# Kernel tuning notes

Measured on AMD Instinct MI355X. Metric: run time of the kernel, lower is better.

The kernel has to match this reference:

```python
"""Two-layer interleaved hybrid streaming-encoder trunk (chunk-causal, CHUNK = 64).

Layer i uses token mixer (i mod 2): layer 0 = multi-scale retention (RetNet,
chunkwise-recurrent form), layer 1 = Mamba-2 SSD mixer (grouped B/C, causal
depthwise conv, SiLU gate, chunked scan). Every layer is followed by a dense
squared-ReLU MLP. Every sub-layer uses sandwich RMSNorm:
    h = h + RMSNorm_post(sublayer(RMSNorm_pre(h))).

Inputs : x (BATCH, SEQ, D_MODEL) float32 plus per-layer parameters (stacked on a
         leading layer axis per parameter family).
Output : (BATCH, SEQ, D_MODEL).
"""
import math
import jax, jax.numpy as jnp
from jax import lax

D_MODEL = 2048
BATCH = 2
SEQ = 8192
DEPTH = 2

CHUNK = 64
N_MIXERS = 2
N_RET_LAYERS = (DEPTH + 1) // 2
N_SSD_LAYERS = DEPTH // 2
RMS_EPS = 1e-6

RET_HEAD_DK = 256
RET_HEADS = D_MODEL // RET_HEAD_DK
RET_QK = RET_HEADS * RET_HEAD_DK
RET_HEAD_DV = 2 * RET_HEAD_DK
RET_V = RET_HEADS * RET_HEAD_DV
RET_IN = 2 * RET_QK + 2 * RET_V
ROPE_BASE = 10000.0
GN_EPS = 1e-5

SSD_EXPAND = 2
SSD_D_INNER = SSD_EXPAND * D_MODEL
SSD_HEADDIM = 64
SSD_HEADS = SSD_D_INNER // SSD_HEADDIM
SSD_GROUPS = 8
SSD_HEADS_PER_GROUP = SSD_HEADS // SSD_GROUPS
SSD_STATE = 128
SSD_CONV_W = 4
SSD_CONV_DIM = SSD_D_INNER + 2 * SSD_GROUPS * SSD_STATE
SSD_IN = SSD_D_INNER + SSD_CONV_DIM + SSD_HEADS
SSD_NORM_GROUPS = SSD_GROUPS

D_FF = 4 * D_MODEL


def rms_norm(x, w):
    xf = x.astype(jnp.float32)
    y = xf * lax.rsqrt(jnp.mean(xf * xf, axis=-1, keepdims=True) + RMS_EPS)
    return (y * w.astype(jnp.float32)).astype(x.dtype)


def to_chunks(t):
    b, s = t.shape[:2]
    return jnp.moveaxis(t.reshape(b, s // CHUNK, CHUNK, *t.shape[2:]), 1, 0)


def from_chunks(t):
    t = jnp.moveaxis(t, 0, 1)
    return t.reshape(t.shape[0], t.shape[1] * t.shape[2], *t.shape[3:])


def rotary(t, pos):
    half = t.shape[-1] // 2
    inv_freq = ROPE_BASE ** (-jnp.arange(half, dtype=jnp.float32) / half)
    ang = pos.astype(jnp.float32)[:, None] * inv_freq[None, :]
    cos = jnp.cos(ang)[None, :, None, :]
    sin = jnp.sin(ang)[None, :, None, :]
    t1, t2 = t[..., :half], t[..., half:]
    return jnp.concatenate([t1 * cos - t2 * sin, t1 * sin + t2 * cos], axis=-1)


def retention_mixer(u, w_in, gn_w, w_out):
    """Multi-scale retention, chunkwise-recurrent, chunk-causal.
    Within a chunk: decay gamma^|n-m| (whole chunk visible); across chunks the
    standard RetNet recurrence R_i = gamma^B R_{i-1} + K^T (V * zeta)."""
    b, s, _ = u.shape
    f32 = jnp.float32
    proj = u @ w_in
    q, k, v, g = jnp.split(proj, [RET_QK, 2 * RET_QK, 2 * RET_QK + RET_V], axis=-1)
    pos = jnp.arange(s)
    q = rotary(q.astype(f32).reshape(b, s, RET_HEADS, RET_HEAD_DK), pos)
    k = rotary(k.astype(f32).reshape(b, s, RET_HEADS, RET_HEAD_DK), pos) * (RET_HEAD_DK ** -0.5)
    v = v.astype(f32).reshape(b, s, RET_HEADS, RET_HEAD_DV)

    log_gamma = jnp.log1p(-jnp.exp2(-5.0 - jnp.arange(RET_HEADS, dtype=f32)))
    idx = jnp.arange(CHUNK, dtype=f32)
    dist = jnp.abs(idx[:, None] - idx[None, :])
    dmat = jnp.exp(dist[None] * log_gamma[:, None, None])
    xi = jnp.exp((idx[:, None] + 1.0) * log_gamma[None, :])
    zeta = jnp.exp((CHUNK - 1.0 - idx)[:, None] * log_gamma[None, :])
    chunk_decay = jnp.exp(CHUNK * log_gamma)

    def step(state, inp):
        qc, kc, vc = inp
        scores = jnp.einsum('blhd,bmhd->bhlm', qc, kc) * dmat[None]
        inner = jnp.einsum('bhlm,bmhv->blhv', scores, vc)
        cross = jnp.einsum('blhd,bhdv->blhv', qc, state) * xi[None, :, :, None]
        state = state * chunk_decay[None, :, None, None] + jnp.einsum(
            'bmhd,bmhv->bhdv', kc * zeta[None, :, :, None], vc)
        return state, inner + cross

    state0 = jnp.zeros((b, RET_HEADS, RET_HEAD_DK, RET_HEAD_DV), f32)
    _, o = lax.scan(step, state0, (to_chunks(q), to_chunks(k), to_chunks(v)))
    o = from_chunks(o)
    mu = jnp.mean(o, axis=-1, keepdims=True)
    var = jnp.mean(jnp.square(o - mu), axis=-1, keepdims=True)
    o = ((o - mu) * lax.rsqrt(var + GN_EPS)).reshape(b, s, RET_V) * gn_w.astype(f32)
    y = jax.nn.silu(g.astype(f32)) * o
    return y.astype(u.dtype) @ w_out


def causal_depthwise_conv(t, w, bias):
    s = t.shape[1]
    width = w.shape[0]
    tp = jnp.pad(t, ((0, 0), (width - 1, 0), (0, 0)))
    out = bias[None, None, :]
    for tap in range(width):
        out = out + tp[:, tap:tap + s, :] * w[tap][None, None, :]
    return out


def ssd_mixer(u, w_in, conv_w, conv_b, dt_bias, a_log, d_skip, norm_w, w_out):
    """Mamba-2 SSD mixer with grouped B/C, chunked scan over CHUNK-frame chunks."""
    b, s, _ = u.shape
    f32 = jnp.float32
    G, R, P, N = SSD_GROUPS, SSD_HEADS_PER_GROUP, SSD_HEADDIM, SSD_STATE
    proj = u @ w_in
    z, xbc, dt = jnp.split(proj, [SSD_D_INNER, SSD_D_INNER + SSD_CONV_DIM], axis=-1)
    xbc = jax.nn.silu(causal_depthwise_conv(xbc, conv_w, conv_b))
    xs, bm, cm = jnp.split(xbc, [SSD_D_INNER, SSD_D_INNER + G * N], axis=-1)
    xs = xs.astype(f32).reshape(b, s, G, R, P)
    bm = bm.astype(f32).reshape(b, s, G, N)
    cm = cm.astype(f32).reshape(b, s, G, N)
    dt = jax.nn.softplus(dt.astype(f32) + dt_bias.astype(f32)).reshape(b, s, G, R)
    a = -jnp.exp(a_log.astype(f32)).reshape(G, R)
    da = dt * a[None, None]
    xdt = xs * dt[..., None]
    tril = jnp.tril(jnp.ones((CHUNK, CHUNK), dtype=bool))

    def step(state, inp):
        xc, ac, bc, cc = inp
        acum = jnp.cumsum(ac, axis=1)
        seg = acum[:, :, None] - acum[:, None, :]
        lmat = jnp.exp(jnp.where(tril[None, :, :, None, None], seg, -jnp.inf))
        cb = jnp.einsum('blgn,bsgn->blsg', cc, bc)
        y_diag = jnp.einsum('blsgr,bsgrp->blgrp', cb[..., None] * lmat, xc)
        y_off = jnp.einsum('blgn,bgrpn->blgrp', cc, state) * jnp.exp(acum)[..., None]
        decay_to_end = jnp.exp(acum[:, -1:] - acum)
        state = state * jnp.exp(acum[:, -1])[..., None, None] + jnp.einsum(
            'bsgn,bsgrp->bgrpn', bc, xc * decay_to_end[..., None])
        return state, y_diag + y_off

    state0 = jnp.zeros((b, G, R, P, N), f32)
    _, ys = lax.scan(step, state0, (to_chunks(xdt), to_chunks(da), to_chunks(bm), to_chunks(cm)))
    y = from_chunks(ys) + d_skip.astype(f32).reshape(G, R)[None, None, :, :, None] * xs
    y = y.reshape(b, s, SSD_D_INNER) * jax.nn.silu(z.astype(f32))
    yg = y.reshape(b, s, SSD_NORM_GROUPS, SSD_D_INNER // SSD_NORM_GROUPS)
    yg = yg * lax.rsqrt(jnp.mean(yg * yg, axis=-1, keepdims=True) + RMS_EPS)
    y = yg.reshape(b, s, SSD_D_INNER) * norm_w.astype(f32)
    return y.astype(u.dtype) @ w_out


def sq_relu_mlp(u, w_up, w_down):
    h = jax.nn.relu(u @ w_up)
    return (h * h) @ w_down


def setup_inputs(seed: int = 0) -> dict:
    key = jax.random.key(seed)
    ks = jax.random.split(key, 20)
    f32 = jnp.float32

    def nrm(k, shape, scale):
        return jax.random.normal(k, shape, f32) * scale

    def gain(k, shape):
        return 1.0 + 0.05 * jax.random.normal(k, shape, f32)

    x = jax.random.normal(ks[0], (BATCH, SEQ, D_MODEL), f32)
    norm_mix_pre = gain(ks[1], (DEPTH, D_MODEL))
    norm_mix_post = gain(ks[2], (DEPTH, D_MODEL))
    norm_ffn_pre = gain(ks[3], (DEPTH, D_MODEL))
    norm_ffn_post = gain(ks[4], (DEPTH, D_MODEL))

    ret_w_in = nrm(ks[5], (N_RET_LAYERS, D_MODEL, RET_IN), D_MODEL ** -0.5)
    ret_gn_w = gain(ks[6], (N_RET_LAYERS, RET_V))
    ret_w_out = nrm(ks[7], (N_RET_LAYERS, RET_V, D_MODEL), RET_V ** -0.5)

    ssd_w_in = nrm(ks[8], (N_SSD_LAYERS, D_MODEL, SSD_IN), D_MODEL ** -0.5)
    ssd_conv_w = nrm(ks[9], (N_SSD_LAYERS, SSD_CONV_W, SSD_CONV_DIM), SSD_CONV_W ** -0.5)
    ssd_conv_b = nrm(ks[10], (N_SSD_LAYERS, SSD_CONV_DIM), 0.02)
    dt0 = jnp.exp(jax.random.uniform(ks[11], (N_SSD_LAYERS, SSD_HEADS), f32,
                                     math.log(1e-3), math.log(1e-1)))
    ssd_dt_bias = dt0 + jnp.log(-jnp.expm1(-dt0))
    ssd_a_log = jnp.log(jax.random.uniform(ks[12], (N_SSD_LAYERS, SSD_HEADS), f32, 1.0, 16.0))
    ssd_d = gain(ks[13], (N_SSD_LAYERS, SSD_HEADS))
    ssd_norm_w = gain(ks[14], (N_SSD_LAYERS, SSD_D_INNER))
    ssd_w_out = nrm(ks[15], (N_SSD_LAYERS, SSD_D_INNER, D_MODEL), SSD_D_INNER ** -0.5)

    mlp_w_up = nrm(ks[16], (DEPTH, D_MODEL, D_FF), D_MODEL ** -0.5)
    mlp_w_down = nrm(ks[17], (DEPTH, D_FF, D_MODEL), D_FF ** -0.5)

    return {"x": x,
            "norm_mix_pre": norm_mix_pre, "norm_mix_post": norm_mix_post,
            "norm_ffn_pre": norm_ffn_pre, "norm_ffn_post": norm_ffn_post,
            "ret_w_in": ret_w_in, "ret_gn_w": ret_gn_w, "ret_w_out": ret_w_out,
            "ssd_w_in": ssd_w_in, "ssd_conv_w": ssd_conv_w, "ssd_conv_b": ssd_conv_b,
            "ssd_dt_bias": ssd_dt_bias, "ssd_a_log": ssd_a_log, "ssd_d": ssd_d,
            "ssd_norm_w": ssd_norm_w, "ssd_w_out": ssd_w_out,
            "mlp_w_up": mlp_w_up, "mlp_w_down": mlp_w_down}


def reference(x, norm_mix_pre, norm_mix_post, norm_ffn_pre, norm_ffn_post,
              ret_w_in, ret_gn_w, ret_w_out,
              ssd_w_in, ssd_conv_w, ssd_conv_b, ssd_dt_bias, ssd_a_log, ssd_d,
              ssd_norm_w, ssd_w_out, mlp_w_up, mlp_w_down):
    h = x
    for i in range(DEPTH):
        j = i // N_MIXERS
        u = rms_norm(h, norm_mix_pre[i])
        if i % N_MIXERS == 0:
            m = retention_mixer(u, ret_w_in[j], ret_gn_w[j], ret_w_out[j])
        else:
            m = ssd_mixer(u, ssd_w_in[j], ssd_conv_w[j], ssd_conv_b[j], ssd_dt_bias[j],
                          ssd_a_log[j], ssd_d[j], ssd_norm_w[j], ssd_w_out[j])
        h = h + rms_norm(m, norm_mix_post[i])
        u = rms_norm(h, norm_ffn_pre[i])
        h = h + rms_norm(sq_relu_mlp(u, mlp_w_up[i], mlp_w_down[i]), norm_ffn_post[i])
    return h
```

## Files before the change

kernel.hip:

```cpp
#include <hip/hip_runtime.h>
#include <hip/hip_cooperative_groups.h>
#include <cstdio>
namespace cg = cooperative_groups;

#define LAS __attribute__((address_space(3)))
typedef unsigned short bf16_t;
typedef short bf16x8 __attribute__((ext_vector_type(8)));
typedef short s16x4 __attribute__((ext_vector_type(4)));
typedef float f32x4 __attribute__((ext_vector_type(4)));
typedef float f32x2 __attribute__((ext_vector_type(2)));
typedef unsigned u32x4 __attribute__((ext_vector_type(4)));
typedef unsigned u32x2 __attribute__((ext_vector_type(2)));

constexpr int T = 16384, DM = 2048, SEQ = 8192;
constexpr int RIN = 12288;
constexpr int SIN = 10304, SINP = 10496;
constexpr int DFF = 8192;
constexpr int NTHREADS = 512;
constexpr int LDS_BYTES = 131072;

constexpr size_t OFF_WA = 0;
constexpr size_t OFF_WB = 50331648;
constexpr size_t OFF_ACT = OFF_WB + 33554432;
constexpr size_t ACT_BYTES = 402653184;
constexpr size_t HID_BYTES = 268435456;
constexpr size_t OFF_R2 = OFF_ACT + ACT_BYTES;
constexpr size_t R2_BYTES = 134217728;
constexpr size_t OFF_ROT = OFF_R2 + 67108864;
constexpr size_t OFF_HALO = OFF_R2 + 67108864;
constexpr size_t OFF_DTV = OFF_R2 + 67108864 + 16777216;
constexpr size_t WS_END = OFF_R2 + R2_BYTES;

__device__ __forceinline__ unsigned f2bf(float f) { unsigned u = __float_as_uint(f); return (u + 0x7fffu + ((u >> 16) & 1u)) >> 16; }
__device__ __forceinline__ unsigned pk2(float lo, float hi) { return f2bf(lo) | (f2bf(hi) << 16); }
__device__ __forceinline__ float bflo(unsigned w) { return __uint_as_float(w << 16); }
__device__ __forceinline__ float bfhi(unsigned w) { return __uint_as_float(w & 0xffff0000u); }
__device__ __forceinline__ float bf2f(bf16_t b) { return __uint_as_float(((unsigned)b) << 16); }
__device__ __forceinline__ unsigned cvt_pk_bf16(float lo, float hi) { unsigned r; asm volatile("v_cvt_pk_bf16_f32 %0, %1, %2" : "=v"(r) : "v"(lo), "v"(hi)); return r; }
__device__ __forceinline__ float wave_sum(float v) {
#pragma unroll
    for (int o = 32; o >= 1; o >>= 1) v += __shfl_xor(v, o);
    return v;
}
__device__ __forceinline__ int otid() { int t = threadIdx.x; asm volatile("" : "+v"(t)); return t; }
__device__ __forceinline__ float silu(float x) { return x / (1.0f + __expf(-x)); }

__device__ __forceinline__ bf16x8 tr_frag(LAS unsigned char* img, int rs, int kbase, int n0, int lane) {
    const int g = lane >> 4, q = (lane & 15) >> 2, p = lane & 3;
    LAS unsigned char* a0 = img + (kbase + 8 * g + q) * rs + (n0 + 4 * p) * 2;
    s16x4 a = __builtin_amdgcn_ds_read_tr16_b64_v4i16((LAS s16x4*)a0);
    s16x4 b = __builtin_amdgcn_ds_read_tr16_b64_v4i16((LAS s16x4*)(a0 + 4 * rs));
    bf16x8 r = {a[0], a[1], a[2], a[3], b[0], b[1], b[2], b[3]};
    return r;
}

namespace pg8 {
constexpr int BM = 256, BK = 64, HALF = 128, HTB = HALF * BK * 2, STAGE_BYTES = 8 * HTB, NXCD = 8, WGM = 8;
__device__ __forceinline__ int lds_byte(int r, int c) { const int st = (r >> 4) * 2 + (c >> 5), rr = r & 15, cc = c & 31, ob = rr * 64 + cc * 2; return st * 1024 + (ob ^ (((ob >> 9) & 1) << 5)); }
__device__ __forceinline__ void stage_rc(int b, int& R, int& C) { const int st = b / 1024, sb = b % 1024, swz = sb ^ (((sb >> 9) & 1) << 5); R = (st >> 1) * 16 + swz / 64; C = (st & 1) * 32 + (swz % 64) / 2; }
__device__ __forceinline__ int perm32(int rho) { const int n = rho >> 4, i = rho & 15; return 8 * (i >> 2) + 4 * n + (i & 3); }
struct Unit { int pm, pn; };
struct Gemm { const bf16_t* A; const bf16_t* Bt; int M, N, K, lda; int kind; void* out; int ldc; const float* rot; };
struct StaticOrder {
    int nM, nN, nwg, G, c;
    __device__ void init(int M, int N, int G_, int c_) { nM = M / BM; nN = N / BM; nwg = nM * nN; G = G_; c = c_; }
    __device__ bool next(int i, Unit& u) const {
        const long L = (long)i * G + c; if (L >= nwg) return false;
        int wgid = (int)L; { const int q = nwg / NXCD, r = nwg % NXCD, xcd = wgid % NXCD, off = wgid / NXCD; wgid = (xcd < r ? xcd * (q + 1) : r * (q + 1) + (xcd - r) * q) + off; }
        const int nig = WGM * nN, gid = wgid / nig, fm = gid * WGM, gsz = (nM - fm) < WGM ? (nM - fm) : WGM;
        u.pm = fm + ((wgid % nig) % gsz); u.pn = (wgid % nig) / gsz; return true;
    }
};

template <int KIND> __device__ __forceinline__ void epilogue(const Gemm& g, const f32x4 (&acc)[2][2][4][2], const Unit& u, int wr, int wc, int fr, int fq) {
    if constexpr (KIND == 0) {
        float* C = (float*)g.out; const int ldc = g.ldc;
        const int row0 = u.pm * BM + wr * 64 + fr, col0 = u.pn * BM + wc * 32 + 4 * fq;
#pragma unroll
        for (int ai = 0; ai < 2; ++ai)
#pragma unroll
            for (int m = 0; m < 4; ++m) { float* rowp = C + (size_t)(row0 + ai * HALF + m * 16) * ldc + col0;
#pragma unroll
                for (int bj = 0; bj < 2; ++bj)
#pragma unroll
                    for (int n = 0; n < 2; ++n) *(f32x4*)(rowp + bj * HALF + n * 16) = acc[ai][bj][m][n]; }
    } else {
        bf16_t* O = (bf16_t*)g.out; const int ldc = g.ldc;
        const int row0 = u.pm * BM + wr * 64 + fr, col0 = u.pn * BM + wc * 32 + 8 * fq;
        const bool isrot = (KIND == 3) && (u.pn < 16);
        const float sc = (u.pn >= 8) ? 0.0625f : 1.0f;
        constexpr bool relu2 = (KIND == 2);
#pragma unroll
        for (int ai = 0; ai < 2; ++ai)
#pragma unroll
            for (int m = 0; m < 4; ++m) {
                const int row = row0 + ai * HALF + m * 16;
                bf16_t* rowp = O + (size_t)row * ldc + col0;
                const int pos = row & (SEQ - 1);
#pragma unroll
                for (int bj = 0; bj < 2; ++bj) {
                    f32x4 v0 = acc[ai][bj][m][0], v1 = acc[ai][bj][m][1];
                    if (relu2) {
#pragma unroll
                        for (int j = 0; j < 4; ++j) { const float a = fmaxf(v0[j], 0.f), b = fmaxf(v1[j], 0.f); v0[j] = a * a; v1[j] = b * b; }
                    }
                    if (isrot) {
                        const float* rp = g.rot + ((size_t)pos * 128 + 64 * bj + 16 * wc + 4 * fq) * 2;
                        const f32x4 c0 = *(const f32x4*)rp, c1 = *(const f32x4*)(rp + 4);
                        f32x4 r0, r1;
                        r0[0] = v0[0] * c0[0] - v0[1] * c0[1]; r0[1] = v0[0] * c0[1] + v0[1] * c0[0];
                        r0[2] = v0[2] * c0[2] - v0[3] * c0[3]; r0[3] = v0[2] * c0[3] + v0[3] * c0[2];
                        r1[0] = v1[0] * c1[0] - v1[1] * c1[1]; r1[1] = v1[0] * c1[1] + v1[1] * c1[0];
                        r1[2] = v1[2] * c1[2] - v1[3] * c1[3]; r1[3] = v1[2] * c1[3] + v1[3] * c1[2];
                        v0 = r0 * sc; v1 = r1 * sc;
                    }
                    u32x4 w; w.x = cvt_pk_bf16(v0[0], v0[1]); w.y = cvt_pk_bf16(v0[2], v0[3]); w.z = cvt_pk_bf16(v1[0], v1[1]); w.w = cvt_pk_bf16(v1[2], v1[3]);
                    *(u32x4*)(rowp + bj * HALF) = w;
                }
            }
    }
}

template <int KIND> __device__ __forceinline__ void gemm_phase(LAS unsigned char* lds, const Gemm g, const StaticOrder& S) {
    const int tid = otid(), wid = __builtin_amdgcn_readfirstlane(tid >> 6), lane = tid & 63, wr = wid >> 2, wc = wid & 3, fr = lane & 15, fq = lane >> 4;
    const int K = g.K, nt = K / BK, lda = g.lda;
    constexpr bool perm = KIND != 0;
    unsigned voffA[2], voffB[2];
#pragma unroll
    for (int i = 0; i < 2; ++i) { int R, C; stage_rc(tid * 16 + i * 8192, R, C); const int Rb = perm ? ((R & ~31) + perm32(R & 31)) : R;
        voffA[i] = (unsigned)(R * lda + C) * 2u; voffB[i] = (unsigned)(Rb * K + C) * 2u; }
    const size_t kstep = (size_t)(BK * 2);
    const size_t hstepA = (size_t)HALF * lda * 2, hstepB = (size_t)HALF * K * 2;
    const size_t tstepA = 2 * hstepA, tstepB = 2 * hstepB;
    const unsigned ldsw = (unsigned)wid * 1024u;
    const int aoff = lds_byte(wr * 64 + fr, fq * 8), boff = lds_byte(wc * 32 + fr, fq * 8);
#define PG8_SA(b, h) (((b) * 2 + (h)) * HTB)
#define PG8_SB(b, h) ((4 + (b) * 2 + (h)) * HTB)
#define PG8_STAGE(bufoff, gbase, voff) do { _Pragma("unroll") for (int _i = 0; _i < 2; ++_i) \
        __builtin_amdgcn_global_load_lds((const unsigned*)((const char*)(gbase) + (voff)[_i]), (LAS unsigned*)(lds + (bufoff) + ldsw + _i * 8192), 16, 0, 0); } while (0)
#define PG8_LDA(dst, b, h) do { _Pragma("unroll") for (int m = 0; m < 4; ++m) _Pragma("unroll") for (int k = 0; k < 2; ++k) dst[m][k] = *(const LAS bf16x8*)(lds + PG8_SA(b, h) + aoff + m * 2048 + k * 1024); } while (0)
#define PG8_LDB(dst, b, h) do { _Pragma("unroll") for (int n = 0; n < 2; ++n) _Pragma("unroll") for (int k = 0; k < 2; ++k) dst[n][k] = *(const LAS bf16x8*)(lds + PG8_SB(b, h) + boff + n * 2048 + k * 1024); } while (0)
#define PG8_MMA(ai, bj, At, Bt) do { __builtin_amdgcn_s_setprio(1); _Pragma("unroll") for (int m = 0; m < 4; ++m) _Pragma("unroll") for (int n = 0; n < 2; ++n) _Pragma("unroll") for (int k = 0; k < 2; ++k) \
        acc[ai][bj][m][n] = __builtin_amdgcn_mfma_f32_16x16x32_bf16(Bt[n][k], At[m][k], acc[ai][bj][m][n], 0, 0, 0); __builtin_amdgcn_s_setprio(0); } while (0)
#define PG8_WAIT_V(n) asm volatile("s_waitcnt vmcnt(" #n ")" ::: "memory")
#define PG8_WAIT_L(n) asm volatile("s_waitcnt lgkmcnt(" #n ")" ::: "memory")
#define PG8_BAR __builtin_amdgcn_s_barrier()
#define PG8_SCHED __builtin_amdgcn_sched_barrier(0)
    Unit cur, nxt; int ui = 0;
    if (!S.next(0, cur)) return;
    f32x4 acc[2][2][4][2];
#pragma unroll
    for (int a = 0; a < 2; ++a)
#pragma unroll
        for (int b = 0; b < 2; ++b)
#pragma unroll
            for (int m = 0; m < 4; ++m)
#pragma unroll
                for (int n = 0; n < 2; ++n) acc[a][b][m][n] = (f32x4){0.f, 0.f, 0.f, 0.f};
    bf16x8 At[4][2], B0[2][2], B1[2][2];
    const char* cA = (const char*)g.A + (size_t)cur.pm * tstepA; const char* cB = (const char*)g.Bt + (size_t)cur.pn * tstepB;
    PG8_STAGE(PG8_SB(0, 0), cB, voffB); PG8_STAGE(PG8_SA(0, 0), cA, voffA); PG8_STAGE(PG8_SB(0, 1), cB + hstepB, voffB); PG8_STAGE(PG8_SA(0, 1), cA + hstepA, voffA);
    if (wr == 1) PG8_BAR;
    PG8_WAIT_V(4); PG8_BAR;
    PG8_STAGE(PG8_SB(1, 0), cB + kstep, voffB); PG8_STAGE(PG8_SA(1, 0), cA + kstep, voffA); PG8_STAGE(PG8_SB(1, 1), cB + hstepB + kstep, voffB);
    PG8_WAIT_V(6); PG8_BAR;
    for (;;) {
        const bool has_next = S.next(ui + 1, nxt);
        const char* nA = has_next ? (const char*)g.A + (size_t)nxt.pm * tstepA : cA; const char* nB = has_next ? (const char*)g.Bt + (size_t)nxt.pn * tstepB : cB;
        for (int t = 0; t < nt; t += 2) {
            const bool last = (t == nt - 2);
            const char* a1 = cA + (size_t)(t + 1) * kstep;
            const char* a2 = last ? nA : cA + (size_t)(t + 2) * kstep; const char* b2 = last ? nB : cB + (size_t)(t + 2) * kstep;
            const char* a3 = a2 + kstep; const char* b3 = b2 + kstep;
            PG8_LDB(B0, 0, 0); PG8_SCHED; PG8_LDA(At, 0, 0); PG8_STAGE(PG8_SA(1, 1), a1 + hstepA, voffA);
            PG8_WAIT_L(8); PG8_BAR; PG8_WAIT_L(0); PG8_MMA(0, 0, At, B0); PG8_BAR; PG8_SCHED;
            PG8_LDB(B1, 0, 1); PG8_STAGE(PG8_SB(0, 0), b2, voffB);
            PG8_BAR; PG8_WAIT_L(0); PG8_MMA(0, 1, At, B1); PG8_BAR;
            PG8_LDA(At, 0, 1); PG8_STAGE(PG8_SA(0, 0), a2, voffA);
            PG8_BAR; PG8_WAIT_L(0); PG8_MMA(1, 0, At, B0); PG8_BAR; PG8_SCHED;
            PG8_STAGE(PG8_SB(0, 1), b2 + hstepB, voffB);
            PG8_WAIT_V(6); PG8_BAR; PG8_MMA(1, 1, At, B1); PG8_BAR;
            PG8_LDB(B0, 1, 0); PG8_SCHED; PG8_LDA(At, 1, 0); PG8_STAGE(PG8_SA(0, 1), a2 + hstepA, voffA);
            PG8_WAIT_L(8); PG8_BAR; PG8_WAIT_L(0); PG8_MMA(0, 0, At, B0); PG8_BAR; PG8_SCHED;
// ... 276 lines not shown
#pragma unroll
            for (int i = 0; i < 4; ++i) { bias[i] = a[i]; bias[4 + i] = b[i]; } }
        float p3[8], p2[8], p1[8];
        if ((ck & 127) == 0) {
#pragma unroll
            for (int i = 0; i < 8; ++i) { p3[i] = 0.f; p2[i] = 0.f; p1[i] = 0.f; }
        } else {
            const bf16_t* hp = halo + ((size_t)(ck - 1) * 3) * 6144 + col;
            const u32x4 a = *(const u32x4*)hp, b = *(const u32x4*)(hp + 6144), c = *(const u32x4*)(hp + 2 * 6144);
            p3[0] = bflo(a.x); p3[1] = bfhi(a.x); p3[2] = bflo(a.y); p3[3] = bfhi(a.y); p3[4] = bflo(a.z); p3[5] = bfhi(a.z); p3[6] = bflo(a.w); p3[7] = bfhi(a.w);
            p2[0] = bflo(b.x); p2[1] = bfhi(b.x); p2[2] = bflo(b.y); p2[3] = bfhi(b.y); p2[4] = bflo(b.z); p2[5] = bfhi(b.z); p2[6] = bflo(b.w); p2[7] = bfhi(b.w);
            p1[0] = bflo(c.x); p1[1] = bfhi(c.x); p1[2] = bflo(c.y); p1[3] = bfhi(c.y); p1[4] = bflo(c.z); p1[5] = bfhi(c.z); p1[6] = bflo(c.w); p1[7] = bfhi(c.w);
        }
        bf16_t* rp = proj + (size_t)(ck * 64) * SINP + 4096 + col;
        for (int r = 0; r < 64; ++r) {
            const u32x4 xv = *(const u32x4*)(rp + (size_t)r * SINP);
            float x[8] = {bflo(xv.x), bfhi(xv.x), bflo(xv.y), bfhi(xv.y), bflo(xv.z), bfhi(xv.z), bflo(xv.w), bfhi(xv.w)};
            float y[8];
#pragma unroll
            for (int i = 0; i < 8; ++i) { const float s = bias[i] + w[0][i] * p3[i] + w[1][i] * p2[i] + w[2][i] * p1[i] + w[3][i] * x[i]; y[i] = silu(s); p3[i] = p2[i]; p2[i] = p1[i]; p1[i] = x[i]; }
            u32x4 o; o.x = pk2(y[0], y[1]); o.y = pk2(y[2], y[3]); o.z = pk2(y[4], y[5]); o.w = pk2(y[6], y[7]);
            *(u32x4*)(rp + (size_t)r * SINP) = o;
        }
    }
}

__device__ __forceinline__ void ssd_scan(bf16_t* proj, const float* dtv, const float* a_log, const float* d_skip, LAS unsigned char* lds, int wg, int G) {
    const int tid = otid(), lane = tid & 63, wid = __builtin_amdgcn_readfirstlane(tid >> 6), fr = lane & 15, fq = lane >> 4;
    constexpr int CS = 272, XS = 80, WS = 144;
    LAS unsigned char* Cs = lds; LAS unsigned char* Bs = lds + 17408; LAS unsigned char* Xs = lds + 34816; LAS unsigned char* Xw = lds + 39936; LAS unsigned char* Zs = lds + 45056;
    LAS unsigned char* Ws = lds + 50176; LAS unsigned char* Sts = lds + 59392; LAS float* acum = (LAS float*)(lds + 68096); LAS float* dts = (LAS float*)(lds + 68352);
    const int lm = wid >> 1, c2 = wid & 1;
    for (int unit = wg; unit < 256; unit += G) {
        const int grp = unit & 7, ii = unit >> 3, b = ii >> 4, hd = grp * 8 + ((ii & 15) >> 1), ph = ii & 1;
        const float an = -expf(a_log[hd]), dsk = d_skip[hd];
        f32x4 accT[2];
        accT[0] = (f32x4){0.f, 0.f, 0.f, 0.f}; accT[1] = (f32x4){0.f, 0.f, 0.f, 0.f};
        for (int i = tid; i < 8704 / 4; i += NTHREADS) ((LAS unsigned*)Sts)[i] = 0u;
        const bf16_t* base = proj + (size_t)(b * SEQ) * SINP;
        const bf16_t* bb = base + 8192 + grp * 128;
        const bf16_t* cbp = base + 9216 + grp * 128;
        bf16_t* xb = (bf16_t*)base + 4096 + hd * 64 + ph * 32;
        const bf16_t* zb = base + hd * 64 + ph * 32;
        const float* dtp = dtv + (size_t)(b * SEQ) * 64 + hd;
        const int xrow = (tid & 255) >> 2, xch = tid & 3;
        u32x4 rc[2], rb[2], rxz; float rdt = 0.f;
#pragma unroll
        for (int i = 0; i < 2; ++i) { const int idx = i * 512 + tid, row = idx >> 4, ch = idx & 15; rc[i] = *(const u32x4*)(cbp + (size_t)row * SINP + ch * 8); rb[i] = *(const u32x4*)(bb + (size_t)row * SINP + ch * 8); }
        rxz = *(const u32x4*)((tid < 256 ? (const bf16_t*)xb : zb) + (size_t)xrow * SINP + xch * 8);
        if (wid == 0) rdt = dtp[(size_t)lane * 64];
        for (int c = 0; c < 128; ++c) {
#pragma unroll
            for (int i = 0; i < 2; ++i) { const int idx = i * 512 + tid, row = idx >> 4, ch = idx & 15; *(LAS u32x4*)(Cs + row * CS + ch * 16) = rc[i]; *(LAS u32x4*)(Bs + row * CS + ch * 16) = rb[i]; }
            *(LAS u32x4*)((tid < 256 ? Xs : Zs) + xrow * XS + xch * 16) = rxz;
            if (wid == 0) {
                float s = rdt * an;
#pragma unroll
                for (int o = 1; o < 64; o <<= 1) { const float tt = __shfl_up(s, o); if (lane >= o) s += tt; }
                acum[lane] = s; dts[lane] = rdt;
            }
            __syncthreads();
            if (c + 1 < 128) {
                const size_t ro = (size_t)(c + 1) * 64 * SINP;
#pragma unroll
                for (int i = 0; i < 2; ++i) { const int idx = i * 512 + tid, row = idx >> 4, ch = idx & 15; rc[i] = *(const u32x4*)(cbp + ro + (size_t)row * SINP + ch * 8); rb[i] = *(const u32x4*)(bb + ro + (size_t)row * SINP + ch * 8); }
                rxz = *(const u32x4*)((tid < 256 ? (const bf16_t*)xb : zb) + ro + (size_t)xrow * SINP + xch * 8);
                if (wid == 0) rdt = dtp[((size_t)(c + 1) * 64 + lane) * 64];
            }
            const float atot = acum[63];
            float al[4], as_[2], ds_[2];
#pragma unroll
            for (int j = 0; j < 4; ++j) al[j] = acum[lm * 16 + fq * 4 + j];
#pragma unroll
            for (int t = 0; t < 2; ++t) { as_[t] = acum[(c2 * 2 + t) * 16 + fr]; ds_[t] = dts[(c2 * 2 + t) * 16 + fr]; }
            if (tid < 256) {
                const float f = dts[xrow] * expf(atot - acum[xrow]);
                const u32x4 xv = *(const LAS u32x4*)(Xs + xrow * XS + xch * 16);
                u32x4 z; z.x = pk2(bflo(xv.x) * f, bfhi(xv.x) * f); z.y = pk2(bflo(xv.y) * f, bfhi(xv.y) * f); z.z = pk2(bflo(xv.z) * f, bfhi(xv.z) * f); z.w = pk2(bflo(xv.w) * f, bfhi(xv.w) * f);
                *(LAS u32x4*)(Xw + xrow * XS + xch * 16) = z;
            }
            f32x4 aW0 = {0.f, 0.f, 0.f, 0.f}, aW1 = {0.f, 0.f, 0.f, 0.f}, aY = {0.f, 0.f, 0.f, 0.f};
#pragma unroll
            for (int ks = 0; ks < 4; ++ks) {
                const bf16x8 a = *(const LAS bf16x8*)(Cs + (lm * 16 + fr) * CS + ks * 64 + fq * 16);
                const bf16x8 b0 = *(const LAS bf16x8*)(Bs + ((c2 * 2 + 0) * 16 + fr) * CS + ks * 64 + fq * 16);
                const bf16x8 b1 = *(const LAS bf16x8*)(Bs + ((c2 * 2 + 1) * 16 + fr) * CS + ks * 64 + fq * 16);
                const bf16x8 bs = *(const LAS bf16x8*)(Sts + (c2 * 16 + fr) * CS + ks * 64 + fq * 16);
                aW0 = __builtin_amdgcn_mfma_f32_16x16x32_bf16(a, b0, aW0, 0, 0, 0);
                aW1 = __builtin_amdgcn_mfma_f32_16x16x32_bf16(a, b1, aW1, 0, 0, 0);
                aY = __builtin_amdgcn_mfma_f32_16x16x32_bf16(a, bs, aY, 0, 0, 0);
            }
#pragma unroll
            for (int j = 0; j < 4; ++j) { const int l = lm * 16 + fq * 4 + j;
                const int s0 = (c2 * 2 + 0) * 16 + fr, s1 = (c2 * 2 + 1) * 16 + fr;
                const float w0 = (l >= s0) ? aW0[j] * expf(al[j] - as_[0]) * ds_[0] : 0.f;
                const float w1 = (l >= s1) ? aW1[j] * expf(al[j] - as_[1]) * ds_[1] : 0.f;
                *(LAS bf16_t*)(Ws + l * WS + s0 * 2) = (bf16_t)f2bf(w0);
                *(LAS bf16_t*)(Ws + l * WS + s1 * 2) = (bf16_t)f2bf(w1); }
            __syncthreads();
            f32x4 aD = {0.f, 0.f, 0.f, 0.f};
#pragma unroll
            for (int ks = 0; ks < 2; ++ks) {
                const bf16x8 a = *(const LAS bf16x8*)(Ws + (lm * 16 + fr) * WS + ks * 64 + fq * 16);
                const bf16x8 bx = tr_frag(Xs, XS, ks * 32, c2 * 16, lane);
                aD = __builtin_amdgcn_mfma_f32_16x16x32_bf16(a, bx, aD, 0, 0, 0);
            }
            {
                const int pc = c2 * 16 + fr;
                bf16_t* ob = xb + (size_t)(c * 64) * SINP + pc;
#pragma unroll
                for (int j = 0; j < 4; ++j) { const int l = lm * 16 + fq * 4 + j;
                    const float xv = bf2f(*(const LAS bf16_t*)(Xs + l * XS + pc * 2)), zv = bf2f(*(const LAS bf16_t*)(Zs + l * XS + pc * 2));
                    const float y = aD[j] + aY[j] * expf(al[j]) + dsk * xv;
                    ob[(size_t)l * SINP] = (bf16_t)f2bf(y * silu(zv)); }
            }
            const float sdec = expf(atot);
            accT[0] *= sdec; accT[1] *= sdec;
#pragma unroll
            for (int ks = 0; ks < 2; ++ks) {
                const bf16x8 an_ = tr_frag(Bs, CS, ks * 32, wid * 16, lane);
                const bf16x8 bp0 = tr_frag(Xw, XS, ks * 32, 0, lane);
                const bf16x8 bp1 = tr_frag(Xw, XS, ks * 32, 16, lane);
                accT[0] = __builtin_amdgcn_mfma_f32_16x16x32_bf16(an_, bp0, accT[0], 0, 0, 0);
                accT[1] = __builtin_amdgcn_mfma_f32_16x16x32_bf16(an_, bp1, accT[1], 0, 0, 0);
            }
#pragma unroll
            for (int pi = 0; pi < 2; ++pi) {
                u32x2 w; w.x = pk2(accT[pi][0], accT[pi][1]); w.y = pk2(accT[pi][2], accT[pi][3]);
                *(LAS u32x2*)(Sts + (pi * 16 + fr) * CS + (wid * 16 + fq * 4) * 2) = w;
            }
            __syncthreads();
        }
    }
}

__device__ __forceinline__ void ssd_norm(bf16_t* proj, const float* nw, int wg, int G) {
    const int tid_ = otid(); const int wave = tid_ >> 6, lane = tid_ & 63;
    for (int pair = wg * 8 + wave; pair < T * 8; pair += G * 8) {
        const int t = pair >> 3, gr = pair & 7;
        bf16_t* yp = proj + (size_t)t * SINP + 4096 + gr * 512 + lane * 8;
        const u32x4 yv = *(const u32x4*)yp;
        float y[8] = {bflo(yv.x), bfhi(yv.x), bflo(yv.y), bfhi(yv.y), bflo(yv.z), bfhi(yv.z), bflo(yv.w), bfhi(yv.w)};
        float q = 0.f;
#pragma unroll
        for (int e = 0; e < 8; ++e) q += y[e] * y[e];
        const float r = rsqrtf(wave_sum(q) * (1.0f / 512.0f) + 1e-6f);
        const f32x4 w0 = *(const f32x4*)(nw + gr * 512 + lane * 8), w1 = *(const f32x4*)(nw + gr * 512 + lane * 8 + 4);
        u32x4 w; w.x = pk2(y[0] * r * w0[0], y[1] * r * w0[1]); w.y = pk2(y[2] * r * w0[2], y[3] * r * w0[3]);
        w.z = pk2(y[4] * r * w1[0], y[5] * r * w1[1]); w.w = pk2(y[6] * r * w1[2], y[7] * r * w1[3]);
        *(u32x4*)yp = w;
    }
}

struct Params {
    const float* x; const float* nmp; const float* nmq; const float* nfp; const float* nfq;
    const float* ret_w_in; const float* ret_gn_w; const float* ret_w_out;
    const float* ssd_w_in; const float* conv_w; const float* conv_b; const float* dt_bias; const float* a_log; const float* d_skip; const float* ssd_norm_w; const float* ssd_w_out;
    const float* w_up; const float* w_down;
    float* out; unsigned char* ws;
};


__global__ void __launch_bounds__(NTHREADS, 2) mega(Params p) {
    extern __shared__ __attribute__((aligned(16))) unsigned char lds_raw[];
    LAS unsigned char* lds = (LAS unsigned char*)lds_raw;
    cg::grid_group grid = cg::this_grid();
    const int G = gridDim.x, wg = blockIdx.x;
    bf16_t* WA = (bf16_t*)(p.ws + OFF_WA); bf16_t* WB = (bf16_t*)(p.ws + OFF_WB);
    bf16_t* ACT = (bf16_t*)(p.ws + OFF_ACT); bf16_t* U_ACT = (bf16_t*)(p.ws + OFF_ACT + HID_BYTES); bf16_t* F_ACT = (bf16_t*)(p.ws + OFF_ACT + HID_BYTES);
    bf16_t* U_R2 = (bf16_t*)(p.ws + OFF_R2); bf16_t* MF_R2 = (bf16_t*)(p.ws + OFF_R2);
    float* ROT = (float*)(p.ws + OFF_ROT); bf16_t* HALO = (bf16_t*)(p.ws + OFF_HALO); float* DTV = (float*)(p.ws + OFF_DTV);

#define GEMM(KIND, ...) do { const pg8::Gemm gd = pg8::Gemm{__VA_ARGS__}; pg8::StaticOrder S; S.init(gd.M, gd.N, G, wg); pg8::gemm_phase<KIND>(lds, gd, S); grid.sync(); } while (0)
    norm_pass(NormDesc{0, p.x, nullptr, nullptr, nullptr, p.nmp, U_R2}, wg, G);
    convert_w(ConvDesc{p.ret_w_in, WA, 2048, RIN, RIN, 1}, lds, wg, G);
    convert_w(ConvDesc{p.ret_w_out, WB, 4096, 2048, 2048, 0}, lds, wg, G);
    rot_table(ROT, wg, G);
    grid.sync();
    GEMM(3, U_R2, WA, T, RIN, 2048, 2048, 3, ACT, RIN, ROT);
    ret_scan(ACT, lds, wg, G); grid.sync();
    ret_gn(ACT, p.ret_gn_w, wg, G); grid.sync();
    GEMM(1, ACT + 8192, WB, T, 2048, 4096, RIN, 1, MF_R2, 2048, nullptr);
    norm_pass(NormDesc{1, MF_R2, p.x, p.out, p.nmq, p.nfp, U_ACT}, wg, G);
    convert_w(ConvDesc{p.w_up, WA, 2048, DFF, DFF, 0}, lds, wg, G);
    convert_w(ConvDesc{p.w_down, WB, DFF, 2048, 2048, 0}, lds, wg, G);
    grid.sync();
    GEMM(2, U_ACT, WA, T, DFF, 2048, 2048, 2, ACT, DFF, nullptr);
    GEMM(1, ACT, WB, T, 2048, DFF, DFF, 1, F_ACT, 2048, nullptr);
    norm_pass(NormDesc{1, F_ACT, p.out, p.out, p.nfq, p.nmp + DM, U_R2}, wg, G);
    convert_w(ConvDesc{p.ssd_w_in, WA, 2048, SIN, SINP, 0}, lds, wg, G);
    convert_w(ConvDesc{p.ssd_w_out, WB, 4096, 2048, 2048, 0}, lds, wg, G);
    grid.sync();
    GEMM(1, U_R2, WA, T, SINP, 2048, 2048, 1, ACT, SINP, nullptr);
    ssd_pre(ACT, HALO, DTV, p.dt_bias, wg, G); grid.sync();
    ssd_conv(ACT, HALO, p.conv_w, p.conv_b, wg, G); grid.sync();
    ssd_scan(ACT, DTV, p.a_log, p.d_skip, lds, wg, G); grid.sync();
    ssd_norm(ACT, p.ssd_norm_w, wg, G); grid.sync();
    GEMM(1, ACT + 4096, WB, T, 2048, 4096, SINP, 1, MF_R2, 2048, nullptr);
    norm_pass(NormDesc{1, MF_R2, p.out, p.out, p.nmq + DM, p.nfp + DM, U_ACT}, wg, G);
    convert_w(ConvDesc{p.w_up + (size_t)2048 * DFF, WA, 2048, DFF, DFF, 0}, lds, wg, G);
    convert_w(ConvDesc{p.w_down + (size_t)DFF * 2048, WB, DFF, 2048, 2048, 0}, lds, wg, G);
    grid.sync();
    GEMM(2, U_ACT, WA, T, DFF, 2048, 2048, 2, ACT, DFF, nullptr);
    GEMM(1, ACT, WB, T, 2048, DFF, DFF, 1, F_ACT, 2048, nullptr);
    norm_pass(NormDesc{2, F_ACT, p.out, p.out, p.nfq + DM, nullptr, nullptr}, wg, G);
#undef GEMM
}

extern "C" void kernel_launch(void* const* d_in, const int* in_sizes, int n_in, void* d_out, int out_size, void* d_ws, size_t ws_size, hipStream_t stream) {
    static int grid_blocks = 0;
    if (!grid_blocks) {
        int dev = 0, cus = 0, per_cu = 0;
        hipGetDevice(&dev);
        hipDeviceGetAttribute(&cus, hipDeviceAttributeMultiprocessorCount, dev);
        hipFuncSetAttribute((const void*)mega, hipFuncAttributeMaxDynamicSharedMemorySize, LDS_BYTES);
        hipOccupancyMaxActiveBlocksPerMultiprocessor(&per_cu, (const void*)mega, NTHREADS, LDS_BYTES);
        if (per_cu < 1) per_cu = 1;
        grid_blocks = cus * per_cu;
        if (ws_size < WS_END) { fprintf(stderr, "kernel_launch: workspace too small: %zu < %zu\n", ws_size, (size_t)WS_END); grid_blocks = -1; }
    }
    if (grid_blocks < 0) return;
    Params p{};
    p.x = (const float*)d_in[0]; p.nmp = (const float*)d_in[1]; p.nmq = (const float*)d_in[2]; p.nfp = (const float*)d_in[3]; p.nfq = (const float*)d_in[4];
    p.ret_w_in = (const float*)d_in[5]; p.ret_gn_w = (const float*)d_in[6]; p.ret_w_out = (const float*)d_in[7];
    p.ssd_w_in = (const float*)d_in[8]; p.conv_w = (const float*)d_in[9]; p.conv_b = (const float*)d_in[10]; p.dt_bias = (const float*)d_in[11];
    p.a_log = (const float*)d_in[12]; p.d_skip = (const float*)d_in[13]; p.ssd_norm_w = (const float*)d_in[14]; p.ssd_w_out = (const float*)d_in[15];
    p.w_up = (const float*)d_in[16]; p.w_down = (const float*)d_in[17];
    p.out = (float*)d_out; p.ws = (unsigned char*)d_ws;
    void* args[] = {&p};
    hipError_t e = hipLaunchCooperativeKernel((const void*)mega, dim3(grid_blocks), dim3(NTHREADS), args, LDS_BYTES, stream);
    if (e != hipSuccess) fprintf(stderr, "cooperative launch failed: %s (grid %d)\n", hipGetErrorString(e), grid_blocks);
}
```

Baseline: 5.460 ms.

## Replace cooperative grid.sync with hierarchical per-XCD atomic barrier

Swaps the cooperative-groups grid barrier between phases for a custom two-level barrier. Workgroups first count arrivals on their own XCD's counter, then one leader per XCD joins a top-level counter. The goal is to cut barrier latency and cross-die atomic traffic across roughly fifteen phase syncs. The cost is extra LDS bytes and workspace counters, plus spin-timeout escapes that could silently break ordering if a timeout fires.

New measurement: 5.150 ms. 1.06x faster.

```diff
diff --git a/kernel.hip b/kernel.hip
--- a/kernel.hip
+++ b/kernel.hip
@@ -17,7 +17,8 @@
 constexpr int SIN = 10304, SINP = 10496;
 constexpr int DFF = 8192;
 constexpr int NTHREADS = 512;
-constexpr int LDS_BYTES = 131072;
+constexpr int LDS_STAGE = 131072;
+constexpr int LDS_BYTES = LDS_STAGE + 16;
 
 constexpr size_t OFF_WA = 0;
 constexpr size_t OFF_WB = 50331648;
@@ -29,6 +30,7 @@
 constexpr size_t OFF_ROT = OFF_R2 + 67108864;
 constexpr size_t OFF_HALO = OFF_R2 + 67108864;
 constexpr size_t OFF_DTV = OFF_R2 + 67108864 + 16777216;
+constexpr size_t OFF_BAR = OFF_R2 + 100663296;
 constexpr size_t WS_END = OFF_R2 + R2_BYTES;
 
 __device__ __forceinline__ unsigned f2bf(float f) { unsigned u = __float_as_uint(f); return (u + 0x7fffu + ((u >> 16) & 1u)) >> 16; }
@@ -611,6 +613,68 @@
     }
 }
 
+
+#define XB_TMO      128
+#define XB_XCNT(j)  (256  + 64 * (j))
+#define XB_XSUB(j)  (1280 + 64 * (j))
+#define XB_XGEN(j)  (2304 + 64 * (j))
+#define XB_TOP      3328
+#define XB_TOPGEN   3392
+#define XCD_BAR_WORDS 3456
+#define XB_SPIN_CAP (1u << 18)
+__device__ __forceinline__ unsigned xb_ld(unsigned* p)              { return __hip_atomic_load(p, __ATOMIC_RELAXED, __HIP_MEMORY_SCOPE_AGENT); }
+__device__ __forceinline__ unsigned xb_add(unsigned* p, unsigned v) { return __hip_atomic_fetch_add(p, v, __ATOMIC_RELAXED, __HIP_MEMORY_SCOPE_AGENT); }
+__device__ __forceinline__ unsigned xb_xcc_id() { return (unsigned)__builtin_amdgcn_s_getreg((3 << 11) | 20) & 0xFu; }
+#define XB_SPIN(cond, bar) do { unsigned _sp = 0; while (cond) { __builtin_amdgcn_s_sleep(1); \
+    if ((++_sp & 255u) == 0u) { if (xb_ld(&(bar)[XB_TMO])) break; if (_sp > XB_SPIN_CAP) { atomicAdd(&(bar)[XB_TMO], 1u); break; } } } } while (0)
+struct XcdBarrier { unsigned* bar; unsigned x; volatile LAS unsigned* st; };
+__device__ __forceinline__ XcdBarrier xcd_barrier_post(unsigned* bar, volatile LAS unsigned* st) {
+    XcdBarrier b; b.bar = bar; b.x = xb_xcc_id(); b.st = st;
+    if (threadIdx.x == 0) (void)xb_add(&bar[XB_XCNT(b.x)], 1u);
+    return b;
+}
+__device__ __forceinline__ void xcd_barrier_complete(unsigned* bar, unsigned x, unsigned& nloc, unsigned& nx) {
+    const unsigned G = gridDim.x * gridDim.y * gridDim.z;
+    unsigned sum, cnt, mine, sp = 0u;
+    for (;;) {
+        sum = 0u; cnt = 0u; mine = 0u;
+#pragma unroll
+        for (unsigned j = 0; j < 16; ++j) { const unsigned c = xb_ld(&bar[XB_XCNT(j)]); sum += c; cnt += (c > 0u) ? 1u : 0u; mine = (j == x) ? c : mine; }
+        if (sum == G) break;
+        __builtin_amdgcn_s_sleep(1);
+        if ((++sp & 255u) == 0u) { if (xb_ld(&bar[XB_TMO])) break; if (sp > XB_SPIN_CAP) { atomicAdd(&bar[XB_TMO], 1u); break; } }
+    }
+    nloc = mine > 0u ? mine : 1u; nx = cnt > 0u ? cnt : 1u;
+}
+__device__ __forceinline__ void xcd_barrier(const XcdBarrier& b) {
+    asm volatile("s_waitcnt vmcnt(0)" ::: "memory");
+    __syncthreads();
+    if (threadIdx.x == 0) {
+        unsigned* bar = b.bar;
+        __builtin_amdgcn_s_waitcnt(0);
+        unsigned nloc = b.st[0], nx = b.st[1];
+        if (nloc == 0u) { xcd_barrier_complete(bar, b.x, nloc, nx); b.st[0] = nloc; b.st[1] = nx; }
+        const unsigned old = xb_add(&bar[XB_XSUB(b.x)], 1u);
+        const unsigned gen = old / nloc;
+        if (old + 1u == (gen + 1u) * nloc) {
+            __builtin_amdgcn_fence(__ATOMIC_RELEASE, "agent");
+            asm volatile("s_waitcnt vmcnt(0)" ::: "memory");
+            const unsigned og = xb_add(&bar[XB_TOP], 1u);
+            const unsigned tg = og / nx;
+            if (og + 1u == (tg + 1u) * nx) xb_add(&bar[XB_TOPGEN], 1u);
+            else XB_SPIN(xb_ld(&bar[XB_TOPGEN]) == tg, bar);
+            __builtin_amdgcn_fence(__ATOMIC_ACQUIRE, "agent");
+            xb_add(&bar[XB_XGEN(b.x)], 1u);
+            asm volatile("s_waitcnt vmcnt(0)" ::: "memory");
+        } else {
+            XB_SPIN(xb_ld(&bar[XB_XGEN(b.x)]) == gen, bar);
+            __builtin_amdgcn_fence(__ATOMIC_ACQUIRE, "agent");
+            asm volatile("s_waitcnt vmcnt(0)" ::: "memory");
+        }
+    }
+    __syncthreads();
+}
+
 struct Params {
     const float* x; const float* nmp; const float* nmq; const float* nfp; const float* nfq;
     const float* ret_w_in; const float* ret_gn_w; const float* ret_w_out;
@@ -630,40 +694,47 @@
     bf16_t* U_R2 = (bf16_t*)(p.ws + OFF_R2); bf16_t* MF_R2 = (bf16_t*)(p.ws + OFF_R2);
     float* ROT = (float*)(p.ws + OFF_ROT); bf16_t* HALO = (bf16_t*)(p.ws + OFF_HALO); float* DTV = (float*)(p.ws + OFF_DTV);
 
-#define GEMM(KIND, ...) do { const pg8::Gemm gd = pg8::Gemm{__VA_ARGS__}; pg8::StaticOrder S; S.init(gd.M, gd.N, G, wg); pg8::gemm_phase<KIND>(lds, gd, S); grid.sync(); } while (0)
+#define GEMM(KIND, ...) do { const pg8::Gemm gd = pg8::Gemm{__VA_ARGS__}; pg8::StaticOrder S; S.init(gd.M, gd.N, G, wg); pg8::gemm_phase<KIND>(lds, gd, S); GSYNC(); } while (0)
+    unsigned* barw = (unsigned*)(p.ws + OFF_BAR);
+    volatile LAS unsigned* bst = (volatile LAS unsigned*)(lds + LDS_STAGE);
+    if (wg == 0) for (int i = threadIdx.x; i < XCD_BAR_WORDS; i += NTHREADS) barw[i] = 0u;
+    if (threadIdx.x < 2) bst[threadIdx.x] = 0u;
     norm_pass(NormDesc{0, p.x, nullptr, nullptr, nullptr, p.nmp, U_R2}, wg, G);
     convert_w(ConvDesc{p.ret_w_in, WA, 2048, RIN, RIN, 1}, lds, wg, G);
     convert_w(ConvDesc{p.ret_w_out, WB, 4096, 2048, 2048, 0}, lds, wg, G);
     rot_table(ROT, wg, G);
     grid.sync();
+    const XcdBarrier xb = xcd_barrier_post(barw, bst);
+#define GSYNC() xcd_barrier(xb)
     GEMM(3, U_R2, WA, T, RIN, 2048, 2048, 3, ACT, RIN, ROT);
-    ret_scan(ACT, lds, wg, G); grid.sync();
-    ret_gn(ACT, p.ret_gn_w, wg, G); grid.sync();
+    ret_scan(ACT, lds, wg, G); GSYNC();
+    ret_gn(ACT, p.ret_gn_w, wg, G); GSYNC();
     GEMM(1, ACT + 8192, WB, T, 2048, 4096, RIN, 1, MF_R2, 2048, nullptr);
     norm_pass(NormDesc{1, MF_R2, p.x, p.out, p.nmq, p.nfp, U_ACT}, wg, G);
     convert_w(ConvDesc{p.w_up, WA, 2048, DFF, DFF, 0}, lds, wg, G);
     convert_w(ConvDesc{p.w_down, WB, DFF, 2048, 2048, 0}, lds, wg, G);
-    grid.sync();
+    GSYNC();
     GEMM(2, U_ACT, WA, T, DFF, 2048, 2048, 2, ACT, DFF, nullptr);
     GEMM(1, ACT, WB, T, 2048, DFF, DFF, 1, F_ACT, 2048, nullptr);
     norm_pass(NormDesc{1, F_ACT, p.out, p.out, p.nfq, p.nmp + DM, U_R2}, wg, G);
     convert_w(ConvDesc{p.ssd_w_in, WA, 2048, SIN, SINP, 0}, lds, wg, G);
     convert_w(ConvDesc{p.ssd_w_out, WB, 4096, 2048, 2048, 0}, lds, wg, G);
-    grid.sync();
+    GSYNC();
     GEMM(1, U_R2, WA, T, SINP, 2048, 2048, 1, ACT, SINP, nullptr);
-    ssd_pre(ACT, HALO, DTV, p.dt_bias, wg, G); grid.sync();
-    ssd_conv(ACT, HALO, p.conv_w, p.conv_b, wg, G); grid.sync();
-    ssd_scan(ACT, DTV, p.a_log, p.d_skip, lds, wg, G); grid.sync();
-    ssd_norm(ACT, p.ssd_norm_w, wg, G); grid.sync();
+    ssd_pre(ACT, HALO, DTV, p.dt_bias, wg, G); GSYNC();
+    ssd_conv(ACT, HALO, p.conv_w, p.conv_b, wg, G); GSYNC();
+    ssd_scan(ACT, DTV, p.a_log, p.d_skip, lds, wg, G); GSYNC();
+    ssd_norm(ACT, p.ssd_norm_w, wg, G); GSYNC();
     GEMM(1, ACT + 4096, WB, T, 2048, 4096, SINP, 1, MF_R2, 2048, nullptr);
     norm_pass(NormDesc{1, MF_R2, p.out, p.out, p.nmq + DM, p.nfp + DM, U_ACT}, wg, G);
     convert_w(ConvDesc{p.w_up + (size_t)2048 * DFF, WA, 2048, DFF, DFF, 0}, lds, wg, G);
     convert_w(ConvDesc{p.w_down + (size_t)DFF * 2048, WB, DFF, 2048, 2048, 0}, lds, wg, G);
-    grid.sync();
+    GSYNC();
     GEMM(2, U_ACT, WA, T, DFF, 2048, 2048, 2, ACT, DFF, nullptr);
     GEMM(1, ACT, WB, T, 2048, DFF, DFF, 1, F_ACT, 2048, nullptr);
     norm_pass(NormDesc{2, F_ACT, p.out, p.out, p.nfq + DM, nullptr, nullptr}, wg, G);
 #undef GEMM
+#undef GSYNC
 }
 
 extern "C" void kernel_launch(void* const* d_in, const int* in_sizes, int n_in, void* d_out, int out_size, void* d_ws, size_t ws_size, hipStream_t stream) {
```
